# Optimization experiments

Measured on AMD Instinct MI355X. Metric: run time of the kernel, lower is better.

## Reference

```python
"""Hybrid YOCO-style decoder trunk: DEPTH//2 chunked causal gMLP (spatial-gating) layers, then DEPTH-DEPTH//2 multi-head latent attention layers that all read one shared K/V.

Shared K/V: the compressed latent, the rotary key, and the per-head keys and values are computed once from the residual stream after the last gMLP layer.
Conditioning: every sub-layer (and the shared K/V path) is modulated by an adaLN shift/scale, and each residual add uses an adaLN gate from c.

Inputs:  x (BATCH, SEQ, D_MODEL) float32, c (BATCH, D_MODEL) float32, plus the weights.
Output:  (BATCH, SEQ, D_MODEL).
"""
import jax, jax.numpy as jnp
from jax import lax

D_MODEL = 2048
BATCH = 4
SEQ = 8192
DEPTH = 4

N_A_LAYERS = DEPTH // 2
N_B_LAYERS = DEPTH - N_A_LAYERS
GM_WIDTH = 2 * D_MODEL
GM_GROUPS = 16
GM_GROUP_DIM = GM_WIDTH // GM_GROUPS
CHUNK = 128
N_HEADS = 16
QK_NOPE_DIM = 128
QK_ROPE_DIM = 64
V_HEAD_DIM = 128
Q_LORA_RANK = 512
KV_LORA_RANK = 512
ATTN_WIDTH = N_HEADS * V_HEAD_DIM
ROPE_THETA = 10000.0
Q_BLOCK = 128
EPS = 1e-6


def rms_norm(x, g):
    xf = x.astype(jnp.float32)
    y = xf * lax.rsqrt(jnp.mean(xf * xf, axis=-1, keepdims=True) + EPS)
    return (y * g.astype(jnp.float32)).astype(x.dtype)


def layer_norm(x, g, b):
    xf = x.astype(jnp.float32)
    mu = jnp.mean(xf, axis=-1, keepdims=True)
    xc = xf - mu
    y = xc * lax.rsqrt(jnp.mean(xc * xc, axis=-1, keepdims=True) + EPS)
    return (y * g.astype(jnp.float32) + b.astype(jnp.float32)).astype(x.dtype)


def ada_mod(c, w, b):
    return (jax.nn.silu(c) @ w + b)[:, None, :]


def rope_tables(seq_len):
    pos = jnp.arange(seq_len, dtype=jnp.float32)
    inv_freq = ROPE_THETA ** (-jnp.arange(0, QK_ROPE_DIM, 2, dtype=jnp.float32) / QK_ROPE_DIM)
    ang = pos[:, None] * inv_freq[None, :]
    return jnp.cos(ang), jnp.sin(ang)


def apply_rope(x, cos, sin):
    xf = x.astype(jnp.float32)
    x1, x2 = jnp.split(xf, 2, axis=-1)
    return jnp.concatenate([x1 * cos - x2 * sin, x2 * cos + x1 * sin], axis=-1).astype(x.dtype)


def gmlp_mixer(h, w_in, ln_g, ln_b, w_s, b_s, w_out):
    B, S, _ = h.shape
    u, v, z = jnp.split(h @ w_in, 3, axis=-1)
    u = jax.nn.gelu(u)
    v = layer_norm(jax.nn.gelu(v), ln_g, ln_b)
    causal = jnp.tril(jnp.ones((CHUNK, CHUNK), dtype=bool))
    ws = jnp.where(causal, w_s, 0.0).astype(v.dtype)
    vc = v.reshape(B, S // CHUNK, CHUNK, GM_GROUPS, GM_GROUP_DIM)
    mixed = jnp.einsum('gts,bnsgc->bntgc', ws, vc) + b_s.T[None, None, :, :, None].astype(v.dtype)
    y = u * mixed.reshape(B, S, GM_WIDTH) * jax.nn.silu(z)
    return y @ w_out


def mla_shared_kv(h, w_dkv, g_kva, w_ukv, g_kn, g_kr, cos, sin):
    B, S, _ = h.shape
    c_kv, k_r = jnp.split(h @ w_dkv, [KV_LORA_RANK], axis=-1)
    c_kv = rms_norm(c_kv, g_kva)
    kv = (c_kv @ w_ukv).reshape(B, S, N_HEADS, QK_NOPE_DIM + V_HEAD_DIM)
    k_nope, v = jnp.split(kv, [QK_NOPE_DIM], axis=-1)
    k_nope = rms_norm(k_nope, g_kn)
    k_rope = apply_rope(rms_norm(k_r, g_kr), cos, sin)
    return k_nope, k_rope, v


def causal_block_attention(q_nope, q_rope, k_nope, k_rope, v):
    B, S, H, _ = q_nope.shape
    nb = S // Q_BLOCK
    scale = (QK_NOPE_DIM + QK_ROPE_DIM) ** -0.5
    qn = q_nope.reshape(B, nb, Q_BLOCK, H, QK_NOPE_DIM).transpose(1, 0, 2, 3, 4)
    qr = q_rope.reshape(B, nb, Q_BLOCK, H, QK_ROPE_DIM).transpose(1, 0, 2, 3, 4)
    k_pos = jnp.arange(S)

    def block(args):
        qn_b, qr_b, i = args
        s = (jnp.einsum('bqhd,bkhd->bhqk', qn_b, k_nope)
             + jnp.einsum('bqhr,bkr->bhqk', qr_b, k_rope)).astype(jnp.float32) * scale
        q_pos = i * Q_BLOCK + jnp.arange(Q_BLOCK)
        s = jnp.where(k_pos[None, :] <= q_pos[:, None], s, -jnp.inf)
        p = jax.nn.softmax(s, axis=-1).astype(v.dtype)
        return jnp.einsum('bhqk,bkhd->bqhd', p, v)

    o = lax.map(block, (qn, qr, jnp.arange(nb)))
    return o.transpose(1, 0, 2, 3, 4).reshape(B, S, H, V_HEAD_DIM)


def mla_mixer(h, k_nope, k_rope, v, w_in, g_qa, w_uq, g_qn, g_qr, w_out, cos, sin):
    B, S, _ = h.shape
    c_q, z = jnp.split(h @ w_in, [Q_LORA_RANK], axis=-1)
    q = (rms_norm(c_q, g_qa) @ w_uq).reshape(B, S, N_HEADS, QK_NOPE_DIM + QK_ROPE_DIM)
    q_nope, q_rope = jnp.split(q, [QK_NOPE_DIM], axis=-1)
    q_nope = rms_norm(q_nope, g_qn)
    q_rope = apply_rope(rms_norm(q_rope, g_qr), cos[:, None, :], sin[:, None, :])
    o = causal_block_attention(q_nope, q_rope, k_nope, k_rope, v)
    y = o.reshape(B, S, ATTN_WIDTH) * jax.nn.silu(z)
    return y @ w_out


def setup_inputs(seed: int = 0) -> dict:
    key = jax.random.key(seed)
    ks = iter(jax.random.split(key, 32))
    D = D_MODEL

    def nrm(shape, std):
        return std * jax.random.normal(next(ks), shape, jnp.float32)

    return {
        "x": nrm((BATCH, SEQ, D), 1.0),
        "c": nrm((BATCH, D), 1.0),
        "ada_w": nrm((DEPTH, D, 3 * D), 0.5 * D ** -0.5),
        "ada_b": nrm((DEPTH, 3 * D), 0.02),
        "norm_g": 1.0 + nrm((DEPTH, D), 0.02),
        "a_w_in": nrm((N_A_LAYERS, D, 3 * GM_WIDTH), D ** -0.5),
        "a_ln_g": 1.0 + nrm((N_A_LAYERS, GM_WIDTH), 0.02),
        "a_ln_b": nrm((N_A_LAYERS, GM_WIDTH), 0.02),
        "a_w_s": nrm((N_A_LAYERS, GM_GROUPS, CHUNK, CHUNK), CHUNK ** -0.5),
        "a_b_s": 1.0 + nrm((N_A_LAYERS, GM_GROUPS, CHUNK), 0.1),
        "a_w_out": nrm((N_A_LAYERS, GM_WIDTH, D), GM_WIDTH ** -0.5),
        "kv_ada_w": nrm((D, 2 * D), 0.5 * D ** -0.5),
        "kv_ada_b": nrm((2 * D,), 0.02),
        "kv_norm_g": 1.0 + nrm((D,), 0.02),
        "kv_w_dkv": nrm((D, KV_LORA_RANK + QK_ROPE_DIM), D ** -0.5),
        "kv_g_kva": 1.0 + nrm((KV_LORA_RANK,), 0.02),
        "kv_w_ukv": nrm((KV_LORA_RANK, N_HEADS * (QK_NOPE_DIM + V_HEAD_DIM)), KV_LORA_RANK ** -0.5),
        "kv_g_kn": 1.0 + nrm((QK_NOPE_DIM,), 0.02),
        "kv_g_kr": 1.0 + nrm((QK_ROPE_DIM,), 0.02),
        "b_w_in": nrm((N_B_LAYERS, D, Q_LORA_RANK + ATTN_WIDTH), D ** -0.5),
        "b_g_qa": 1.0 + nrm((N_B_LAYERS, Q_LORA_RANK), 0.02),
        "b_w_uq": nrm((N_B_LAYERS, Q_LORA_RANK, N_HEADS * (QK_NOPE_DIM + QK_ROPE_DIM)), Q_LORA_RANK ** -0.5),
        "b_g_qn": 1.0 + nrm((N_B_LAYERS, QK_NOPE_DIM), 0.02),
        "b_g_qr": 1.0 + nrm((N_B_LAYERS, QK_ROPE_DIM), 0.02),
        "b_w_out": nrm((N_B_LAYERS, ATTN_WIDTH, D), ATTN_WIDTH ** -0.5),
    }


def reference(x, c, ada_w, ada_b, norm_g, a_w_in, a_ln_g, a_ln_b, a_w_s, a_b_s, a_w_out,
              kv_ada_w, kv_ada_b, kv_norm_g, kv_w_dkv, kv_g_kva, kv_w_ukv, kv_g_kn, kv_g_kr,
              b_w_in, b_g_qa, b_w_uq, b_g_qn, b_g_qr, b_w_out):
    cos, sin = rope_tables(x.shape[1])
    k_nope = k_rope = v = None
    for i in range(DEPTH):
        if i == N_A_LAYERS:
            kv_shift, kv_scale = jnp.split(ada_mod(c, kv_ada_w, kv_ada_b), 2, axis=-1)
            h_kv = rms_norm(x, kv_norm_g) * (1.0 + kv_scale) + kv_shift
            k_nope, k_rope, v = mla_shared_kv(h_kv, kv_w_dkv, kv_g_kva, kv_w_ukv, kv_g_kn, kv_g_kr, cos, sin)
        shift, scale, gate = jnp.split(ada_mod(c, ada_w[i], ada_b[i]), 3, axis=-1)
        h = rms_norm(x, norm_g[i]) * (1.0 + scale) + shift
        if i < N_A_LAYERS:
            out = gmlp_mixer(h, a_w_in[i], a_ln_g[i], a_ln_b[i], a_w_s[i], a_b_s[i], a_w_out[i])
        else:
            j = i - N_A_LAYERS
            out = mla_mixer(h, k_nope, k_rope, v, b_w_in[j], b_g_qa[j], b_w_uq[j], b_g_qn[j],
                            b_g_qr[j], b_w_out[j], cos, sin)
        x = x + gate * out
    return x
```

## Files before the change

### kernel.hip

```cpp
#include <hip/hip_runtime.h>
#include <hip/hip_cooperative_groups.h>
#include <cstdio>
#include <cstdint>
namespace cg = cooperative_groups;

#ifndef PHSEL
#define PHSEL 0xFFFF
#endif
#ifndef REP_ATTN
#define REP_ATTN 1
#endif
#ifndef REP_MIX
#define REP_MIX 1
#endif
#ifndef REP_AIN
#define REP_AIN 1
#endif
#ifndef REP_GEMM
#define REP_GEMM 1
#endif
#ifndef REP_LIGHT
#define REP_LIGHT 1
#endif
#ifndef MK_SINGLE
// ... 606 lines not shown
                u32x2 w = {cvt_pk_bf16(o[0], o[1]), cvt_pk_bf16(o[2], o[3])};
                *(u32x2*)(h2 + (size_t)row * DM + k) = w;
            }
        }
    }
}

__device__ __forceinline__ void phase_mix(const int TID, const int BID, unsigned char* shm, bf16_t* P, const bf16_t* GVT, const float* stats, const bf16_t* ws16, const float* b_s, const float* ln_g, const float* ln_b, const bool ident) {
    constexpr int LD = 136;
    bf16_t* VTl = (bf16_t*)shm;
    bf16_t* WsL = (bf16_t*)(shm + 256 * LD * 2);
    float* st = (float*)(shm + 256 * LD * 2 + 128 * LD * 2);
    const int tid = TID, lane = tid & 63, wid = tid >> 6, l15 = lane & 15, l4 = lane >> 4;
    for (int chunk = BID; chunk < T / 128; chunk += gridDim.x) {
        const int t0 = chunk * 128;
        __syncthreads();
        if (tid < 128) {
            const f32x4* sp = (const f32x4*)(stats + (size_t)(t0 + tid) * 64);
            float s = 0.f, ss = 0.f;
#pragma unroll
            for (int i = 0; i < 16; ++i) { const f32x4 v = sp[i]; s += v[0] + v[2]; ss += v[1] + v[3]; }
            const float mean = s * (1.0f / 4096.0f);
            const float var = ss * (1.0f / 4096.0f) - mean * mean;
            st[2 * tid] = mean; st[2 * tid + 1] = rsqrtf(fmaxf(var, 0.f) + EPS);
        }
        __syncthreads();
        for (int g = 0; g < 16; ++g) {
#pragma unroll
            for (int i = 0; i < 4; ++i) {
                const int id = tid + 512 * i, t = id >> 4, s8 = (id & 15) * 8;
                *(u32x4*)(WsL + t * LD + s8) = *(const u32x4*)(ws16 + ((size_t)g * 128 + t) * 128 + s8);
            }
#pragma unroll
            for (int i = 0; i < 8; ++i) {
                const int id = tid + 512 * i, c = id >> 4, s8 = (id & 15) * 8;
                const u32x4 raw = *(const u32x4*)(GVT + (size_t)(g * 256 + c) * T + t0 + s8);
                const float gg = ln_g[g * 256 + c], bb = ln_b[g * 256 + c];
                float r[8];
#pragma unroll
                for (int q = 0; q < 4; ++q) { r[2 * q] = bflo(raw[q]); r[2 * q + 1] = bfhi(raw[q]); }
#pragma unroll
                for (int q = 0; q < 4; ++q) {
                    const f32x4 mr = *(const f32x4*)(st + 2 * (s8 + 2 * q));
                    r[2 * q] = (r[2 * q] - mr[0]) * mr[1] * gg + bb;
                    r[2 * q + 1] = (r[2 * q + 1] - mr[2]) * mr[3] * gg + bb;
                }
                *(u32x4*)(VTl + c * LD + s8) = pack8f(r);
            }
            __syncthreads();
            f32x4 acc[2][8];
#pragma unroll
            for (int cb = 0; cb < 2; ++cb)
#pragma unroll
                for (int tb = 0; tb < 8; ++tb) acc[cb][tb] = (f32x4){0.f, 0.f, 0.f, 0.f};
#pragma unroll
            for (int ks = 0; ks < 4; ++ks) {
                bf16x8 vf[2];
#pragma unroll
                for (int cb = 0; cb < 2; ++cb) vf[cb] = *(const bf16x8*)(VTl + (wid * 32 + cb * 16 + l15) * LD + ks * 32 + l4 * 8);
#pragma unroll
                for (int tb = 0; tb < 8; ++tb) {
                    if (tb >= 2 * ks) {
                        const bf16x8 wf = *(const bf16x8*)(WsL + (tb * 16 + l15) * LD + ks * 32 + l4 * 8);
#pragma unroll
                        for (int cb = 0; cb < 2; ++cb) acc[cb][tb] = __builtin_amdgcn_mfma_f32_16x16x32_bf16(vf[cb], wf, acc[cb][tb], 0, 0, 0);
                    }
                }
            }
            __syncthreads();
            {
                bf16_t* OutL = (bf16_t*)shm;
#pragma unroll
                for (int tb = 0; tb < 8; ++tb) {
                    const int t = tb * 16 + l15;
                    const float bs = b_s[g * 128 + t];
#pragma unroll
                    for (int cb = 0; cb < 2; ++cb) {
                        const f32x4 a = acc[cb][tb];
                        u32x2 o = {cvt_pk_bf16(a[0] + bs, a[1] + bs), cvt_pk_bf16(a[2] + bs, a[3] + bs)};
                        *(u32x2*)(OutL + t * 264 + wid * 32 + cb * 16 + l4 * 4) = o;
                    }
                }
                __syncthreads();
#pragma unroll
                for (int i = 0; i < 8; ++i) {
                    const int id = tid + 512 * i, blk = id >> 10, t = (id >> 3) & 127, c8 = (id & 7) * 8;
                    bf16_t* pp = P + ((size_t)(g * 4 + blk) * T + t0 + t) * 64 + c8;
                    const u32x4 pv = *(const u32x4*)pp;
                    const u32x4 mv = *(const u32x4*)(OutL + t * 264 + blk * 64 + c8);
                    u32x4 o;
#pragma unroll
                    for (int q = 0; q < 4; ++q) o[q] = ident ? (pv[q] | (mv[q] & 0u)) : cvt_pk_bf16(bflo(pv[q]) * bflo(mv[q]), bfhi(pv[q]) * bfhi(mv[q]));
                    *(u32x4*)pp = o;
                }
            }
            __syncthreads();
        }
    }
}

__device__ __forceinline__ void phase_kpost(const int TID, const int BID, bf16_t* KN, const float* KRAW, bf16_t* KROPE, const float* g_kn, const float* g_kr, const float* cosT, const float* sinT, const bool ident) {
    const int lane = TID & 63, wid = TID >> 6;
    const int gw = BID * 8 + wid, nw = gridDim.x * 8;
    {
        const int sub = lane >> 4, l16 = lane & 15;
        const f32x4 ga = *(const f32x4*)(g_kn + l16 * 8), gb = *(const f32x4*)(g_kn + l16 * 8 + 4);
        const size_t nrows = (size_t)T * 16;
        for (size_t r0 = (size_t)gw * 4 + sub; r0 < nrows; r0 += (size_t)nw * 16) {
            u32x4 raw[4];
#pragma unroll
            for (int u = 0; u < 4; ++u) { const size_t r = r0 + (size_t)u * nw * 4; if (r < nrows) raw[u] = *(const u32x4*)(KN + r * 128 + l16 * 8); }
#pragma unroll
            for (int u = 0; u < 4; ++u) {
                const size_t r = r0 + (size_t)u * nw * 4;
                float v[8]; float ss = 0.f;
#pragma unroll
                for (int q = 0; q < 4; ++q) { v[2 * q] = bflo(raw[u][q]); v[2 * q + 1] = bfhi(raw[u][q]); ss += v[2 * q] * v[2 * q] + v[2 * q + 1] * v[2 * q + 1]; }
                ss += __shfl_xor(ss, 1); ss += __shfl_xor(ss, 2); ss += __shfl_xor(ss, 4); ss += __shfl_xor(ss, 8);
                const float rs = rsqrtf((ss + EPS * 128.0f) * (1.0f / 128.0f));
#pragma unroll
                for (int e = 0; e < 8; ++e) v[e] = v[e] * rs * (e < 4 ? ga[e & 3] : gb[e & 3]);
                if (r < nrows) *(u32x4*)(KN + r * 128 + l16 * 8) = ident ? raw[u] : pack8f(v);
            }
        }
    }
    {
        const float gk = g_kr[lane];
        for (int t0 = gw; t0 < T; t0 += nw * 4) {
            float xs[4];
#pragma unroll
            for (int u = 0; u < 4; ++u) { const int t = t0 + u * nw; xs[u] = t < T ? KRAW[(size_t)t * 64 + lane] : 0.f; }
#pragma unroll
            for (int u = 0; u < 4; ++u) {
                const int t = t0 + u * nw;
                const float x = xs[u];
                float ss = x * x;
#pragma unroll
                for (int o = 32; o >= 1; o >>= 1) ss += __shfl_xor(ss, o);
                const float y = x * rsqrtf((ss + EPS * 64.0f) * (1.0f / 64.0f)) * gk;
                const float other = __shfl_xor(y, 32);
                const int pos = t & (SEQ - 1), i = lane & 31;
                if (t < T) {
                    const float c = cosT[pos * 32 + i], s = sinT[pos * 32 + i];
                    const float o = lane < 32 ? (y * c - other * s) : (y * c + other * s);
                    KROPE[(size_t)t * 64 + lane] = (bf16_t)(cvt_pk_bf16(o, 0.f) & 0xffffu);
                }
            }
        }
    }
}

__device__ __forceinline__ void phase_attn(const int TID, const int BID, unsigned char* shm, const bf16_t* Q, const bf16_t* KN, const bf16_t* KR, const bf16_t* VT, const bf16_t* Zs, bf16_t* Y,
                                           const float* g_qn, const float* g_qr, const float* cosT, const float* sinT) {
    constexpr int KROWB = 400, VROWB = 144, KBYTES = 64 * KROWB, BUFB = KBYTES + 128 * VROWB;
    const int tid = TID, wid = __builtin_amdgcn_readfirstlane(tid >> 6), lane = tid & 63, lq = lane & 31, hi = lane >> 5;
    const int kn_r = tid >> 4, kn_c = tid & 15;
    const int kr_r = tid >> 3, kr_c = tid & 7;
    const int v_r = tid >> 3, v_c = tid & 7;
    const unsigned koff = kn_r * 2048 + kn_c * 8, roff = kr_r * 64 + kr_c * 8, voff = (unsigned)v_r * T + v_c * 8;
    const int kfrag = lq * KROWB + hi * 16;
    const int vfrag = KBYTES + lq * VROWB + hi * 16;
    for (int item = BID; item < 1024; item += gridDim.x) {
        const int bh = item >> 4, pr = item & 15, b = bh >> 4, h = bh & 15;
        const int tokb = b * SEQ;
        for (int half = 0; half < 2; ++half) {
            const int qb = half == 0 ? (31 - pr) : pr;
            const int q0 = qb * 256, nt = 4 * (qb + 1);
            int lqo = lq, hio = hi; asm volatile("" : "+v"(lqo), "+v"(hio));
            const int qrow = q0 + wid * 32 + lq;
            const int qrow_o = q0 + wid * 32 + lqo;
            bf16x8 qf[12];
            {
                const bf16_t* qp = Q + (size_t)(tokb + qrow_o) * 3072 + h * 192 + hio * 8;
#pragma unroll
                for (int ks = 0; ks < 12; ++ks) qf[ks] = *(const bf16x8*)(qp + ks * 16);
                float ssn = 0.f, ssr = 0.f;
#pragma unroll
                for (int ks = 0; ks < 12; ++ks)
#pragma unroll
                    for (int j = 0; j < 8; ++j) { const float v = bf2f((unsigned short)qf[ks][j]); if (ks < 8) ssn += v * v; else ssr += v * v; }
                ssn = x32_sum(ssn); ssr = x32_sum(ssr);
                const float rn = rsqrtf((ssn + EPS * 128.0f) * (1.0f / 128.0f)) * QSCALE;
                const float rr = rsqrtf((ssr + EPS * 64.0f) * (1.0f / 64.0f));
#pragma unroll
                for (int ks = 0; ks < 8; ++ks) {
                    const f32x4 ga = *(const f32x4*)(g_qn + ks * 16 + hio * 8), gb = *(const f32x4*)(g_qn + ks * 16 + hio * 8 + 4);
                    float r[8];
#pragma unroll
                    for (int j = 0; j < 8; ++j) r[j] = bf2f((unsigned short)qf[ks][j]) * rn * (j < 4 ? ga[j & 3] : gb[j & 3]);
                    const u32x4 o = pack8f(r);
                    qf[ks] = *(const bf16x8*)&o;
                }
#pragma unroll
                for (int kk = 0; kk < 2; ++kk) {
                    const int i0 = 16 * kk + 8 * hio;
                    float r1[8], r2[8];
#pragma unroll
                    for (int j = 0; j < 8; ++j) {
                        const float x1 = bf2f((unsigned short)qf[8 + kk][j]) * rr * g_qr[i0 + j];
                        const float x2 = bf2f((unsigned short)qf[10 + kk][j]) * rr * g_qr[32 + i0 + j];
                        const float c = cosT[qrow_o * 32 + i0 + j], s = sinT[qrow_o * 32 + i0 + j];
                        r1[j] = (x1 * c - x2 * s) * QSCALE; r2[j] = (x2 * c + x1 * s) * QSCALE;
                    }
                    const u32x4 o1 = pack8f(r1), o2 = pack8f(r2);
                    qf[8 + kk] = *(const bf16x8*)&o1; qf[10 + kk] = *(const bf16x8*)&o2;
                }
            }
            f32x16 O[4];
#pragma unroll
            for (int d = 0; d < 4; ++d)
#pragma unroll
                for (int r = 0; r < 16; ++r) O[d][r] = 0.f;
            float m_run = 0.f, l_run = 0.f; bool mz = true;
            u32x4 st0, st1, st2, st3, st4;
#define ATT_ISSUE_K(t_) do { const size_t tok0 = (size_t)tokb + (size_t)(t_) * 64; \
                const bf16_t* knb = uniform_ptr(KN + tok0 * 2048 + h * 128); const bf16_t* krb = uniform_ptr(KR + tok0 * 64); \
                st0 = *(const u32x4*)(knb + koff); \
                st1 = *(const u32x4*)(knb + koff + 32 * 2048); \
                st2 = *(const u32x4*)(krb + roff); } while (0)
#define ATT_ISSUE_V(t_) do { const size_t tok0 = (size_t)tokb + (size_t)(t_) * 64; \
                const bf16_t* vtb = uniform_ptr(VT + (size_t)(h * 128) * T + tok0); \
                st3 = *(const u32x4*)(vtb + voff); \
                st4 = *(const u32x4*)(vtb + voff + 64 * T); } while (0)
#define ATT_WRITE(buf_) do { unsigned char* bp = shm + (buf_) * BUFB; \
                *(u32x4*)(bp + kn_r * KROWB + kn_c * 16) = st0; \
                *(u32x4*)(bp + (kn_r + 32) * KROWB + kn_c * 16) = st1; \
                *(u32x4*)(bp + kr_r * KROWB + 256 + kr_c * 16) = st2; \
                *(u32x4*)(bp + KBYTES + v_r * VROWB + v_c * 16) = st3; \
                *(u32x4*)(bp + KBYTES + (v_r + 64) * VROWB + v_c * 16) = st4; } while (0)
            __syncthreads();
            ATT_ISSUE_K(0); ATT_ISSUE_V(0);
            ATT_WRITE(0);
            __syncthreads();
            for (int t = 0; t < nt; ++t) {
                const bool has_next = (t + 1 < nt);
                const int rel = t - (nt - 4);
                const bool active = rel <= (wid >> 1);
                const unsigned char* bp = shm + (t & 1) * BUFB;
                bf16x8 pf[4];
#define SB_() __builtin_amdgcn_sched_barrier(0)
#define LDKH_(dst, h_, ks0_) do { _Pragma("unroll") for (int j_ = 0; j_ < 4; ++j_) dst[j_] = *(const bf16x8*)(bp + kfrag + (h_) * 12800 + ((ks0_) + j_) * 32); } while (0)
#define MMH_(S_, src, ks0_) do { _Pragma("unroll") for (int j_ = 0; j_ < 4; ++j_) S_ = __builtin_amdgcn_mfma_f32_32x32x16_bf16(src[j_], qf[(ks0_) + j_], S_, 0, 0, 0); } while (0)
#define LDVK_(dst, kk_) do { _Pragma("unroll") for (int j_ = 0; j_ < 4; ++j_) dst[j_] = *(const bf16x8*)(bp + vfrag + j_ * 4608 + (kk_) * 32); } while (0)
#define MMVK_(src, kk_) do { _Pragma("unroll") for (int j_ = 0; j_ < 4; ++j_) O[j_] = __builtin_amdgcn_mfma_f32_32x32x16_bf16(src[j_], pf[kk_], O[j_], 0, 0, 0); } while (0)
#define EXPR_(S_, r0_, r1_) do { _Pragma("unroll") for (int r_ = (r0_); r_ < (r1_); ++r_) { S_[r_] = __builtin_amdgcn_exp2f(S_[r_]); ps += S_[r_]; } } while (0)
#define PACK_(S_, k0_) do { u32x4 a_ = {cvt_pk_bf16(S_[0], S_[1]), cvt_pk_bf16(S_[2], S_[3]), cvt_pk_bf16(S_[4], S_[5]), cvt_pk_bf16(S_[6], S_[7])}; \
                        u32x4 b_ = {cvt_pk_bf16(S_[8], S_[9]), cvt_pk_bf16(S_[10], S_[11]), cvt_pk_bf16(S_[12], S_[13]), cvt_pk_bf16(S_[14], S_[15])}; \
                        pf[k0_] = *(const bf16x8*)&a_; pf[(k0_) + 1] = *(const bf16x8*)&b_; } while (0)
#define HALFPRE_(S_, koff_, EXTRA_) do { \
                        if (rel >= 0) { const int dq = qrow - t * 64 - 4 * hi - (koff_); float ninf_; asm volatile("v_mov_b32 %0, 0xff800000" : "=v"(ninf_)); \
                            _Pragma("unroll") for (int r_ = 0; r_ < 16; ++r_) { const int c_ = (r_ & 3) + 8 * (r_ >> 2); if (c_ > dq) S_[r_] = ninf_; } } \
                        float mx = S_[0]; \
                        _Pragma("unroll") for (int r_ = 1; r_ < 16; ++r_) mx = fmaxf(mx, S_[r_]); \
                        mx = x32_max(mx); \
                        const bool first_ = (t == 0) && ((koff_) == 0); \
                        const bool viol = (mx > 12.0f) || (first_ && mx < -64.0f); \
                        const bool fast = mz && (__builtin_amdgcn_ballot_w64(viol) == 0ull); \
                        if (!fast) { \
                            mz = false; \
                            const float mn = first_ ? mx : fmaxf(m_run, mx); \
                            const float alpha = first_ ? 1.0f : __builtin_amdgcn_exp2f(m_run - mn); \
                            m_run = mn; l_run *= alpha; EXTRA_ \
                            _Pragma("unroll") for (int r_ = 0; r_ < 16; ++r_) S_[r_] -= mn; \
                            _Pragma("unroll") for (int d_ = 0; d_ < 4; ++d_) _Pragma("unroll") for (int r_ = 0; r_ < 16; ++r_) O[d_][r_] *= alpha; \
                        } } while (0)
                f32x16 S1;
                float ps = 0.f;
                bf16x8 fc[4];
                if (active) {
                    f32x16 S0;
#pragma unroll
                    for (int r = 0; r < 16; ++r) { S0[r] = 0.f; S1[r] = 0.f; }
                    bf16x8 fa[4], fb[4];
                    LDKH_(fa, 0, 0); SB_();
                    LDKH_(fb, 0, 4); SB_(); MMH_(S0, fa, 0); SB_();
                    LDKH_(fa, 0, 8); SB_(); MMH_(S0, fb, 4); SB_();
                    LDKH_(fb, 1, 0); SB_(); MMH_(S0, fa, 8); SB_();
                    LDKH_(fa, 1, 4); SB_(); MMH_(S1, fb, 0); HALFPRE_(S0, 0, ); SB_();
                    LDKH_(fb, 1, 8); SB_(); MMH_(S1, fa, 4); EXPR_(S0, 0, 8); SB_();
                    LDVK_(fc, 0); SB_(); MMH_(S1, fb, 8); EXPR_(S0, 8, 16); SB_();
                    PACK_(S0, 0);
                }
                if (has_next) { ATT_ISSUE_K(t + 1); ATT_ISSUE_V(t + 1); }
                if (active) {
                    bf16x8 fb[4];
#define RESC_P0_ { ps *= alpha; { u32x4 w_ = *(const u32x4*)&pf[1]; \
                        _Pragma("unroll") for (int q_ = 0; q_ < 4; ++q_) w_[q_] = cvt_pk_bf16(bflo(w_[q_]) * alpha, bfhi(w_[q_]) * alpha); pf[1] = *(const bf16x8*)&w_; } }
                    LDVK_(fb, 1); SB_(); MMVK_(fc, 0); HALFPRE_(S1, 32, RESC_P0_); SB_();
#undef RESC_P0_
                    LDVK_(fc, 2); SB_(); MMVK_(fb, 1); EXPR_(S1, 0, 16); SB_();
                    PACK_(S1, 2);
                    l_run += ps;
                    LDVK_(fb, 3); SB_(); MMVK_(fc, 2); SB_();
                    MMVK_(fb, 3); SB_();
                }
#undef SB_
#undef LDKH_
#undef MMH_
#undef LDVK_
#undef MMVK_
#undef EXPR_
#undef PACK_
#undef HALFPRE_
                if (has_next) ATT_WRITE((t + 1) & 1);
                __syncthreads();
            }
#undef ATT_ISSUE_K
#undef ATT_ISSUE_V
#undef ATT_WRITE
            const float lt = x32_sum(l_run);
            const float inv = 1.0f / lt;
            int lqe = lq, hie = hi; asm volatile("" : "+v"(lqe), "+v"(hie));
            const size_t yoff = (size_t)(tokb + q0 + wid * 32 + lqe) * 2048 + h * 128 + 4 * hie;
            const bf16_t* zp = Zs + yoff; bf16_t* yp = Y + yoff;
#pragma unroll
            for (int db = 0; db < 4; ++db)
#pragma unroll
                for (int g4 = 0; g4 < 4; ++g4) {
                    bf16_t* pp = yp + db * 32 + g4 * 8;
                    const u32x2 zv = *(const u32x2*)(zp + db * 32 + g4 * 8);
                    u32x2 o = {cvt_pk_bf16(O[db][4 * g4 + 0] * inv * bflo(zv[0]), O[db][4 * g4 + 1] * inv * bfhi(zv[0])),
                               cvt_pk_bf16(O[db][4 * g4 + 2] * inv * bflo(zv[1]), O[db][4 * g4 + 3] * inv * bfhi(zv[1]))};
                    *(u32x2*)pp = o;
                }
        }
    }
}

enum { PH_PREP = 0, PH_NORM_A0, PH_AIN0, PH_MIX0, PH_AOUT0, PH_NORM_A1, PH_AIN1, PH_MIX1, PH_AOUT1, PH_NORM_KV, PH_DKV_BIN0, PH_UKV_UQ0, PH_KPOST, PH_ATTN0, PH_BOUT0,
       PH_NORM_B1, PH_BIN1, PH_UQ1, PH_ATTN1, PH_BOUT1, NPH };
#if REP_GEMM == 2
#define RG_(x) x, x,
#else
#define RG_(x) x,
#endif
#if REP_AIN == 2
#define RI_(x) x, x,
#else
#define RI_(x) x,
#endif
#if REP_MIX == 2
#define RM_(x) x, (x) | 0x80,
#else
#define RM_(x) x,
#endif
#if REP_ATTN == 2
#define RA_(x) x, x,
#else
#define RA_(x) x,
#endif
#if REP_LIGHT == 2
#define RL_(x) x, x,
#else
#define RL_(x) x,
#endif
__device__ const int g_seq[] = { RL_(PH_PREP) RL_(PH_NORM_A0) RI_(PH_AIN0) RM_(PH_MIX0) RG_(PH_AOUT0) RL_(PH_NORM_A1) RI_(PH_AIN1) RM_(PH_MIX1) PH_AOUT1, RL_(PH_NORM_KV) RG_(PH_DKV_BIN0) RG_(PH_UKV_UQ0)
                                           RM_(PH_KPOST) RA_(PH_ATTN0) PH_BOUT0, RL_(PH_NORM_B1) RG_(PH_BIN1) RG_(PH_UQ1) RA_(PH_ATTN1) PH_BOUT1 };
constexpr int NSEQ = (int)(sizeof(g_seq) / sizeof(int));

__global__ void __launch_bounds__(512, 2) mega(Params p) {
    extern __shared__ __attribute__((aligned(16))) unsigned char shm[];
    LAS unsigned char* lds = (LAS unsigned char*)shm;
    const int wid_s = __builtin_amdgcn_readfirstlane((int)(threadIdx.x >> 6));
    for (int pi = p.ph_lo; pi < p.ph_hi; ++pi) {
        const int phv = g_seq[pi]; const int ph = phv & 0x7f; const bool ident = (phv & 0x80) != 0;
        int lane_; asm volatile("v_mbcnt_lo_u32_b32 %0, -1, 0\n\tv_mbcnt_hi_u32_b32 %0, -1, %0" : "=v"(lane_));
        int TID = wid_s * 64 + lane_, BID = blockIdx.x; unsigned long long zoff_ = 0; asm volatile("" : "+s"(zoff_)); unsigned char* ws = p.ws + zoff_;
        asm volatile("" : "+v"(TID), "+s"(BID));
        const float* mod = (const float*)(ws + WS_MOD);
        const float* kvmod = (const float*)(ws + WS_KVMOD);
        const float* cosT = (const float*)(ws + WS_COS);
        const float* sinT = (const float*)(ws + WS_SIN);
        switch (ph) {
#if PHSEL & 1
        case PH_PREP: phase_prep(TID, BID, p, ws, shm); break;
#endif
#if PHSEL & 2
        case PH_NORM_A0: case PH_NORM_A1: case PH_NORM_B1: {
            const int l = ph == PH_NORM_A0 ? 0 : (ph == PH_NORM_A1 ? 1 : 3);
            const float* x = l == 0 ? p.in[I_X] : p.out;
            const float* m = mod + (size_t)l * 4 * 6144;
            phase_norm(TID, BID, x, p.in[I_NORM_G] + l * DM, m, m + 2048, 6144, (bf16_t*)(ws + WA_H), nullptr, nullptr, nullptr, 0, nullptr);
        } break;
#endif
#if PHSEL & 4
        case PH_NORM_KV: {
            const float* m = mod + (size_t)2 * 4 * 6144;
            phase_norm(TID, BID, p.out, p.in[I_NORM_G] + 2 * DM, m, m + 2048, 6144, (bf16_t*)(ws + WB_H), p.in[I_KV_NORM_G], kvmod, kvmod + 2048, 4096, (bf16_t*)(ws + WB_HKV));
        } break;
#endif
#if PHSEL & 8
        case PH_AIN0: case PH_AIN1: {
            const int l = ph == PH_AIN0 ? 0 : 1;
            const bf16_t* W = (const bf16_t*)(ws + WS_WINA) + (size_t)l * 12288 * 2048;
            EpiUZ E{(bf16_t*)(ws + WA_P)};
            run_gemm(TID, BID, lds, (const bf16_t*)(ws + WA_H), W, T, 8192, 2048, E);
            EpiGVT E2{(bf16_t*)(ws + WA_GVT), (float*)(ws + WA_STATS)};
            run_gemm(TID, BID, lds, W + (size_t)8192 * 2048, (const bf16_t*)(ws + WA_H), 4096, T, 2048, E2);
        } break;
#endif
#if PHSEL & 16
        case PH_MIX0: case PH_MIX1: {
            const int l = ph == PH_MIX0 ? 0 : 1;
            phase_mix(TID, BID, shm, (bf16_t*)(ws + WA_P), (const bf16_t*)(ws + WA_GVT), (const float*)(ws + WA_STATS), (const bf16_t*)(ws + WS_WS16) + (size_t)l * 16 * 128 * 128, p.in[I_A_B_S] + l * 16 * 128,
                      p.in[I_A_LN_G] + l * GMW, p.in[I_A_LN_B] + l * GMW, ident);
        } break;
#endif
#if PHSEL & 32
        case PH_AOUT0: case PH_AOUT1: case PH_BOUT0: case PH_BOUT1: {
            const int l = ph == PH_AOUT0 ? 0 : (ph == PH_AOUT1 ? 1 : (ph == PH_BOUT0 ? 2 : 3));
            const float* xin = l == 0 ? p.in[I_X] : p.out;
            EpiRes E{xin, p.out, mod + (size_t)l * 4 * 6144 + 4096, 6144};
            const bf16_t* A = l < 2 ? (const bf16_t*)(ws + WA_P) : (const bf16_t*)(ws + WB_Y);
            const bf16_t* Bt = l < 2 ? (const bf16_t*)(ws + WS_WOUTA) + (size_t)l * 2048 * 4096 : (const bf16_t*)(ws + WS_WOUTB) + (size_t)(l - 2) * 2048 * 2048;
            run_gemm(TID, BID, lds, A, Bt, T, 2048, l < 2 ? 4096 : 2048, E, l < 2);
        } break;
#endif
#if PHSEL & 64
        case PH_DKV_BIN0: case PH_BIN1: {
            if (ph == PH_DKV_BIN0) {
                EpiLat<0> E{(bf16_t*)(ws + WB_CKV), (float*)(ws + WB_SSQKV), (float*)(ws + WB_KRAW), nullptr};
                run_gemm(TID, BID, lds, (const bf16_t*)(ws + WB_HKV), (const bf16_t*)(ws + WS_WDKV), T, 768, 2048, E);
            }
            const int j = ph == PH_DKV_BIN0 ? 0 : 1;
            EpiLat<1> E{(bf16_t*)(ws + WB_CQ), (float*)(ws + WB_SSQQ), nullptr, (bf16_t*)(ws + WB_Z)};
            run_gemm(TID, BID, lds, (const bf16_t*)(ws + WB_H), (const bf16_t*)(ws + WS_WINB) + (size_t)j * 2560 * 2048, T, 2560, 2048, E);
        } break;
#endif
#if PHSEL & 128
        case PH_UKV_UQ0: case PH_UQ1: {
            if (ph == PH_UKV_UQ0) {
                EpiScaled E{(bf16_t*)(ws + WB_KN), 2048, (const float*)(ws + WB_SSQKV)};
                run_gemm(TID, BID, lds, (const bf16_t*)(ws + WB_CKV), (const bf16_t*)(ws + WS_WKN), T, 2048, 512, E);
                EpiVT E2{(bf16_t*)(ws + WB_VT), (const float*)(ws + WB_SSQKV)};
                run_gemm(TID, BID, lds, (const bf16_t*)(ws + WS_WV), (const bf16_t*)(ws + WB_CKV), 2048, T, 512, E2);
            }
            const int j = ph == PH_UKV_UQ0 ? 0 : 1;
            EpiScaled E{(bf16_t*)(ws + WB_Q), 3072, (const float*)(ws + WB_SSQQ)};
            run_gemm(TID, BID, lds, (const bf16_t*)(ws + WB_CQ), (const bf16_t*)(ws + WS_WUQ) + (size_t)j * 3072 * 512, T, 3072, 512, E);
        } break;
#endif
#if PHSEL & 256
        case PH_KPOST:
            phase_kpost(TID, BID, (bf16_t*)(ws + WB_KN), (const float*)(ws + WB_KRAW), (bf16_t*)(ws + WB_KROPE), p.in[I_KV_G_KN], p.in[I_KV_G_KR], cosT, sinT, ident);
            break;
#endif
#if PHSEL & 512
        case PH_ATTN0: case PH_ATTN1: {
            const int j = ph == PH_ATTN0 ? 0 : 1;
            phase_attn(TID, BID, shm, (const bf16_t*)(ws + WB_Q), (const bf16_t*)(ws + WB_KN), (const bf16_t*)(ws + WB_KROPE), (const bf16_t*)(ws + WB_VT), (const bf16_t*)(ws + WB_Z), (bf16_t*)(ws + WB_Y),
                       p.in[I_B_G_QN] + j * 128, p.in[I_B_G_QR] + j * 64, cosT, sinT);
        } break;
#endif
        default: break;
        }
        if (pi + 1 < p.ph_hi) {
            if (pi == p.ph_lo) cg::this_grid().sync();
            else grid_bar((unsigned*)(p.ws + WS_BAR), (unsigned)(pi - p.ph_lo), TID, BID);
        }
    }
}

// ... 30 lines not shown
```

Measured before the change: 10.33 ms.

## Software-pipeline MLA attention with direct global-to-LDS loads and swizzled layout

Replaces the register-staged double-buffered K/V copy in the attention phase with global_load_lds DMA into a triple-buffered K ring and a double-buffered V, using an XOR-swizzled LDS layout instead of padded rows. The loop is restructured so QK^T for the next tile is computed while softmax and PV run on the current tile's scores. This is meant to hide load latency and softmax cost behind MFMA work and to cut VGPR pressure from staging registers. In exchange it holds two score tiles live, adds a full vmcnt wait each step, and its masking and rescale logic is more intricate.

Result: no change. 10.28 ms (-0.6%).

```diff
diff --git a/kernel.hip b/kernel.hip
--- a/kernel.hip
+++ b/kernel.hip
@@ -782,14 +782,29 @@
 
 __device__ __forceinline__ void phase_attn(const int TID, const int BID, unsigned char* shm, const bf16_t* Q, const bf16_t* KN, const bf16_t* KR, const bf16_t* VT, const bf16_t* Zs, bf16_t* Y,
                                            const float* g_qn, const float* g_qr, const float* cosT, const float* sinT) {
-    constexpr int KROWB = 400, VROWB = 144, KBYTES = 64 * KROWB, BUFB = KBYTES + 128 * VROWB;
+    constexpr int KBYTES = 64 * 384, VBYTES = 128 * 128, VBASE = 3 * KBYTES;
     const int tid = TID, wid = __builtin_amdgcn_readfirstlane(tid >> 6), lane = tid & 63, lq = lane & 31, hi = lane >> 5;
-    const int kn_r = tid >> 4, kn_c = tid & 15;
-    const int kr_r = tid >> 3, kr_c = tid & 7;
-    const int v_r = tid >> 3, v_c = tid & 7;
-    const unsigned koff = kn_r * 2048 + kn_c * 8, roff = kr_r * 64 + kr_c * 8, voff = (unsigned)v_r * T + v_c * 8;
-    const int kfrag = lq * KROWB + hi * 16;
-    const int vfrag = KBYTES + lq * VROWB + hi * 16;
+    unsigned ksrc[3]; bool krope[3]; unsigned vsrc[2];
+#pragma unroll
+    for (int i = 0; i < 3; ++i) {
+        const int p = (wid * 3 + i) * 64 + lane, r = p / 24, cs = p - r * 24;
+        const int c = (cs & ~7) | ((cs & 7) ^ ((r >> 1) & 7));
+        krope[i] = c >= 16;
+        ksrc[i] = krope[i] ? (unsigned)(r * 64 + (c - 16) * 8) : (unsigned)(r * 2048 + c * 8);
+    }
+#pragma unroll
+    for (int i = 0; i < 2; ++i) {
+        const int p = (wid * 2 + i) * 64 + lane, r = p >> 3, cs = p & 7;
+        const int c = cs ^ ((r >> 1) & 7);
+        vsrc[i] = (unsigned)r * T + c * 8;
+    }
+    int kfr[4], vfr[4];
+    {
+        const int x = (lq >> 1) & 7;
+#pragma unroll
+        for (int j = 0; j < 4; ++j) { kfr[j] = lq * 384 + 16 * ((2 * j + hi) ^ x); vfr[j] = lq * 128 + 16 * ((2 * j + hi) ^ x); }
+    }
+    LAS unsigned char* ldsb = (LAS unsigned char*)shm;
     for (int item = BID; item < 1024; item += gridDim.x) {
         const int bh = item >> 4, pr = item & 15, b = bh >> 4, h = bh & 15;
         const int tokb = b * SEQ;
@@ -842,102 +857,108 @@
 #pragma unroll
                 for (int r = 0; r < 16; ++r) O[d][r] = 0.f;
             float m_run = 0.f, l_run = 0.f; bool mz = true;
-            u32x4 st0, st1, st2, st3, st4;
-#define ATT_ISSUE_K(t_) do { const size_t tok0 = (size_t)tokb + (size_t)(t_) * 64; \
-                const bf16_t* knb = uniform_ptr(KN + tok0 * 2048 + h * 128); const bf16_t* krb = uniform_ptr(KR + tok0 * 64); \
-                st0 = *(const u32x4*)(knb + koff); \
-                st1 = *(const u32x4*)(knb + koff + 32 * 2048); \
-                st2 = *(const u32x4*)(krb + roff); } while (0)
-#define ATT_ISSUE_V(t_) do { const size_t tok0 = (size_t)tokb + (size_t)(t_) * 64; \
-                const bf16_t* vtb = uniform_ptr(VT + (size_t)(h * 128) * T + tok0); \
-                st3 = *(const u32x4*)(vtb + voff); \
-                st4 = *(const u32x4*)(vtb + voff + 64 * T); } while (0)
-#define ATT_WRITE(buf_) do { unsigned char* bp = shm + (buf_) * BUFB; \
-                *(u32x4*)(bp + kn_r * KROWB + kn_c * 16) = st0; \
-                *(u32x4*)(bp + (kn_r + 32) * KROWB + kn_c * 16) = st1; \
-                *(u32x4*)(bp + kr_r * KROWB + 256 + kr_c * 16) = st2; \
-                *(u32x4*)(bp + KBYTES + v_r * VROWB + v_c * 16) = st3; \
-                *(u32x4*)(bp + KBYTES + (v_r + 64) * VROWB + v_c * 16) = st4; } while (0)
+#define ATT_DMA(t_, buf_) do { const size_t tok0 = (size_t)tokb + (size_t)(t_) * 64; \
+                const bf16_t* knb = uniform_ptr(KN + tok0 * 2048 + h * 128); const bf16_t* krb = uniform_ptr(KR + tok0 * 64); const bf16_t* vtb = uniform_ptr(VT + (size_t)(h * 128) * T + tok0); \
+                _Pragma("unroll") for (int i_ = 0; i_ < 3; ++i_) { const bf16_t* g_ = (krope[i_] ? krb : knb) + ksrc[i_]; \
+                    __builtin_amdgcn_global_load_lds((const unsigned*)g_, (LAS unsigned*)(ldsb + (buf_) * KBYTES + (wid * 3 + i_) * 1024), 16, 0, 0); } \
+                _Pragma("unroll") for (int i_ = 0; i_ < 2; ++i_) { const bf16_t* g_ = vtb + vsrc[i_]; \
+                    __builtin_amdgcn_global_load_lds((const unsigned*)g_, (LAS unsigned*)(ldsb + VBASE + (buf_) * VBYTES + (wid * 2 + i_) * 1024), 16, 0, 0); } } while (0)
+#define SB_() __builtin_amdgcn_sched_barrier(0)
+#define LDKG_(ks_) do { f[0] = *(const bf16x8*)(kpn + kfr[(ks_) & 3] + ((ks_) / 4) * 128); f[1] = *(const bf16x8*)(kpn + kfr[(ks_) & 3] + 12288 + ((ks_) / 4) * 128); } while (0)
+#define MMKG_(Sa_, Sb_, ks_) do { Sa_ = __builtin_amdgcn_mfma_f32_32x32x16_bf16(f[0], qf[ks_], Sa_, 0, 0, 0); Sb_ = __builtin_amdgcn_mfma_f32_32x32x16_bf16(f[1], qf[ks_], Sb_, 0, 0, 0); } while (0)
+#define LDVK_(dst, kk_) do { _Pragma("unroll") for (int j_ = 0; j_ < 4; ++j_) dst[j_] = *(const bf16x8*)(vp + vfr[kk_] + j_ * 4096); } while (0)
+#define MMVK_(src, kk_) do { _Pragma("unroll") for (int j_ = 0; j_ < 4; ++j_) O[j_] = __builtin_amdgcn_mfma_f32_32x32x16_bf16(src[j_], pf[kk_], O[j_], 0, 0, 0); } while (0)
+#define LDV2_(dst, kk_, dp_) do { dst[0] = *(const bf16x8*)(vp + vfr[kk_] + (2 * (dp_)) * 4096); dst[1] = *(const bf16x8*)(vp + vfr[kk_] + (2 * (dp_) + 1) * 4096); } while (0)
+#define MMV2_(src, kk_, dp_) do { O[2 * (dp_)] = __builtin_amdgcn_mfma_f32_32x32x16_bf16(src[0], pf[kk_], O[2 * (dp_)], 0, 0, 0); O[2 * (dp_) + 1] = __builtin_amdgcn_mfma_f32_32x32x16_bf16(src[1], pf[kk_], O[2 * (dp_) + 1], 0, 0, 0); } while (0)
+#define EXPR_(S_, r0_, r1_) do { _Pragma("unroll") for (int r_ = (r0_); r_ < (r1_); ++r_) { S_[r_] = __builtin_amdgcn_exp2f(S_[r_]); ps += S_[r_]; } } while (0)
+#define ATT_STEP(Sc0_, Sc1_, Sn0_, Sn1_) do { \
+                const int rel = t - (nt - 4); \
+                if (t + 2 < nt) ATT_DMA(t + 2, kb2); \
+                if (rel <= (wid >> 1)) { \
+                    const unsigned char* kpn = shm + kb1 * KBYTES; const unsigned char* vp = shm + VBASE + kb0 * VBYTES; \
+                    bf16x8 f[2]; float ps = 0.f; \
+                    _Pragma("unroll") for (int r_ = 0; r_ < 16; ++r_) { Sn0_[r_] = 0.f; Sn1_[r_] = 0.f; } \
+                    LDKG_(0); SB_(); \
+                    MMKG_(Sn0_, Sn1_, 0); LDKG_(1); \
+                    if (rel >= 0) { const int dq = qrow - t * 64 - 4 * hi; float ninf_; asm volatile("v_mov_b32 %0, 0xff800000" : "=v"(ninf_)); \
+                        _Pragma("unroll") for (int r_ = 0; r_ < 16; ++r_) { const int c_ = (r_ & 3) + 8 * (r_ >> 2); if (c_ > dq) Sc0_[r_] = ninf_; if (c_ + 32 > dq) Sc1_[r_] = ninf_; } } \
+                    SB_(); \
+                    MMKG_(Sn0_, Sn1_, 1); LDKG_(2); \
+                    float mx = fmaxf(Sc0_[0], Sc1_[0]); \
+                    _Pragma("unroll") for (int r_ = 1; r_ < 16; ++r_) mx = fmaxf(mx, fmaxf(Sc0_[r_], Sc1_[r_])); \
+                    SB_(); \
+                    MMKG_(Sn0_, Sn1_, 2); LDKG_(3); \
+                    mx = x32_max(mx); \
+                    const bool fast = mz && (__builtin_amdgcn_ballot_w64((mx > 12.0f) || (t == 0 && mx < -64.0f)) == 0ull); \
+                    if (!fast) { \
+                        mz = false; \
+                        const float mn = (t == 0) ? mx : fmaxf(m_run, mx); \
+                        const float alpha = (t == 0) ? 1.0f : __builtin_amdgcn_exp2f(m_run - mn); \
+                        m_run = mn; l_run *= alpha; \
+                        _Pragma("unroll") for (int r_ = 0; r_ < 16; ++r_) { Sc0_[r_] -= mn; Sc1_[r_] -= mn; } \
+                        _Pragma("unroll") for (int d_ = 0; d_ < 4; ++d_) _Pragma("unroll") for (int r_ = 0; r_ < 16; ++r_) O[d_][r_] *= alpha; \
+                    } \
+                    SB_(); \
+                    MMKG_(Sn0_, Sn1_, 3); LDKG_(4); EXPR_(Sc0_, 0, 4); SB_(); \
+                    MMKG_(Sn0_, Sn1_, 4); LDKG_(5); EXPR_(Sc0_, 4, 8); SB_(); \
+                    MMKG_(Sn0_, Sn1_, 5); LDKG_(6); EXPR_(Sc0_, 8, 12); SB_(); \
+                    MMKG_(Sn0_, Sn1_, 6); LDKG_(7); EXPR_(Sc0_, 12, 16); SB_(); \
+                    MMKG_(Sn0_, Sn1_, 7); LDKG_(8); EXPR_(Sc1_, 0, 4); SB_(); \
+                    MMKG_(Sn0_, Sn1_, 8); LDKG_(9); EXPR_(Sc1_, 4, 8); SB_(); \
+                    MMKG_(Sn0_, Sn1_, 9); LDKG_(10); EXPR_(Sc1_, 8, 12); SB_(); \
+                    MMKG_(Sn0_, Sn1_, 10); LDKG_(11); EXPR_(Sc1_, 12, 16); SB_(); \
+                    bf16x8 pf[4]; \
+                    MMKG_(Sn0_, Sn1_, 11); \
+                    { u32x4 a_ = {cvt_pk_bf16(Sc0_[0], Sc0_[1]), cvt_pk_bf16(Sc0_[2], Sc0_[3]), cvt_pk_bf16(Sc0_[4], Sc0_[5]), cvt_pk_bf16(Sc0_[6], Sc0_[7])}; \
+                      u32x4 b_ = {cvt_pk_bf16(Sc0_[8], Sc0_[9]), cvt_pk_bf16(Sc0_[10], Sc0_[11]), cvt_pk_bf16(Sc0_[12], Sc0_[13]), cvt_pk_bf16(Sc0_[14], Sc0_[15])}; \
+                      u32x4 c_ = {cvt_pk_bf16(Sc1_[0], Sc1_[1]), cvt_pk_bf16(Sc1_[2], Sc1_[3]), cvt_pk_bf16(Sc1_[4], Sc1_[5]), cvt_pk_bf16(Sc1_[6], Sc1_[7])}; \
+                      u32x4 d_ = {cvt_pk_bf16(Sc1_[8], Sc1_[9]), cvt_pk_bf16(Sc1_[10], Sc1_[11]), cvt_pk_bf16(Sc1_[12], Sc1_[13]), cvt_pk_bf16(Sc1_[14], Sc1_[15])}; \
+                      pf[0] = *(const bf16x8*)&a_; pf[1] = *(const bf16x8*)&b_; pf[2] = *(const bf16x8*)&c_; pf[3] = *(const bf16x8*)&d_; } \
+                    l_run += ps; \
+                    SB_(); \
+                    bf16x8 va[2], vb[2]; \
+                    LDV2_(va, 0, 0); SB_(); \
+                    LDV2_(vb, 0, 1); SB_(); MMV2_(va, 0, 0); SB_(); \
+                    LDV2_(va, 1, 0); SB_(); MMV2_(vb, 0, 1); SB_(); \
+                    LDV2_(vb, 1, 1); SB_(); MMV2_(va, 1, 0); SB_(); \
+                    LDV2_(va, 2, 0); SB_(); MMV2_(vb, 1, 1); SB_(); \
+                    LDV2_(vb, 2, 1); SB_(); MMV2_(va, 2, 0); SB_(); \
+                    LDV2_(va, 3, 0); SB_(); MMV2_(vb, 2, 1); SB_(); \
+                    LDV2_(vb, 3, 1); SB_(); MMV2_(va, 3, 0); SB_(); \
+                    MMV2_(vb, 3, 1); SB_(); \
+                } \
+                asm volatile("s_waitcnt vmcnt(0)" ::: "memory"); \
+                __syncthreads(); \
+                { const int k_ = kb0; kb0 = kb1; kb1 = kb2; kb2 = k_; } \
+                ++t; } while (0)
             __syncthreads();
-            ATT_ISSUE_K(0); ATT_ISSUE_V(0);
-            ATT_WRITE(0);
+            ATT_DMA(0, 0); ATT_DMA(1, 1);
+            asm volatile("s_waitcnt vmcnt(0)" ::: "memory");
             __syncthreads();
-            for (int t = 0; t < nt; ++t) {
-                const bool has_next = (t + 1 < nt);
-                const int rel = t - (nt - 4);
-                const bool active = rel <= (wid >> 1);
-                const unsigned char* bp = shm + (t & 1) * BUFB;
-                bf16x8 pf[4];
-#define SB_() __builtin_amdgcn_sched_barrier(0)
-#define LDKH_(dst, h_, ks0_) do { _Pragma("unroll") for (int j_ = 0; j_ < 4; ++j_) dst[j_] = *(const bf16x8*)(bp + kfrag + (h_) * 12800 + ((ks0_) + j_) * 32); } while (0)
-#define MMH_(S_, src, ks0_) do { _Pragma("unroll") for (int j_ = 0; j_ < 4; ++j_) S_ = __builtin_amdgcn_mfma_f32_32x32x16_bf16(src[j_], qf[(ks0_) + j_], S_, 0, 0, 0); } while (0)
-#define LDVK_(dst, kk_) do { _Pragma("unroll") for (int j_ = 0; j_ < 4; ++j_) dst[j_] = *(const bf16x8*)(bp + vfrag + j_ * 4608 + (kk_) * 32); } while (0)
-#define MMVK_(src, kk_) do { _Pragma("unroll") for (int j_ = 0; j_ < 4; ++j_) O[j_] = __builtin_amdgcn_mfma_f32_32x32x16_bf16(src[j_], pf[kk_], O[j_], 0, 0, 0); } while (0)
-#define EXPR_(S_, r0_, r1_) do { _Pragma("unroll") for (int r_ = (r0_); r_ < (r1_); ++r_) { S_[r_] = __builtin_amdgcn_exp2f(S_[r_]); ps += S_[r_]; } } while (0)
-#define PACK_(S_, k0_) do { u32x4 a_ = {cvt_pk_bf16(S_[0], S_[1]), cvt_pk_bf16(S_[2], S_[3]), cvt_pk_bf16(S_[4], S_[5]), cvt_pk_bf16(S_[6], S_[7])}; \
-                        u32x4 b_ = {cvt_pk_bf16(S_[8], S_[9]), cvt_pk_bf16(S_[10], S_[11]), cvt_pk_bf16(S_[12], S_[13]), cvt_pk_bf16(S_[14], S_[15])}; \
-                        pf[k0_] = *(const bf16x8*)&a_; pf[(k0_) + 1] = *(const bf16x8*)&b_; } while (0)
-#define HALFPRE_(S_, koff_, EXTRA_) do { \
-                        if (rel >= 0) { const int dq = qrow - t * 64 - 4 * hi - (koff_); float ninf_; asm volatile("v_mov_b32 %0, 0xff800000" : "=v"(ninf_)); \
-                            _Pragma("unroll") for (int r_ = 0; r_ < 16; ++r_) { const int c_ = (r_ & 3) + 8 * (r_ >> 2); if (c_ > dq) S_[r_] = ninf_; } } \
-                        float mx = S_[0]; \
-                        _Pragma("unroll") for (int r_ = 1; r_ < 16; ++r_) mx = fmaxf(mx, S_[r_]); \
-                        mx = x32_max(mx); \
-                        const bool first_ = (t == 0) && ((koff_) == 0); \
-                        const bool viol = (mx > 12.0f) || (first_ && mx < -64.0f); \
-                        const bool fast = mz && (__builtin_amdgcn_ballot_w64(viol) == 0ull); \
-                        if (!fast) { \
-                            mz = false; \
-                            const float mn = first_ ? mx : fmaxf(m_run, mx); \
-                            const float alpha = first_ ? 1.0f : __builtin_amdgcn_exp2f(m_run - mn); \
-                            m_run = mn; l_run *= alpha; EXTRA_ \
-                            _Pragma("unroll") for (int r_ = 0; r_ < 16; ++r_) S_[r_] -= mn; \
-                            _Pragma("unroll") for (int d_ = 0; d_ < 4; ++d_) _Pragma("unroll") for (int r_ = 0; r_ < 16; ++r_) O[d_][r_] *= alpha; \
-                        } } while (0)
-                f32x16 S1;
-                float ps = 0.f;
-                bf16x8 fc[4];
-                if (active) {
-                    f32x16 S0;
-#pragma unroll
-                    for (int r = 0; r < 16; ++r) { S0[r] = 0.f; S1[r] = 0.f; }
-                    bf16x8 fa[4], fb[4];
-                    LDKH_(fa, 0, 0); SB_();
-                    LDKH_(fb, 0, 4); SB_(); MMH_(S0, fa, 0); SB_();
-                    LDKH_(fa, 0, 8); SB_(); MMH_(S0, fb, 4); SB_();
-                    LDKH_(fb, 1, 0); SB_(); MMH_(S0, fa, 8); SB_();
-                    LDKH_(fa, 1, 4); SB_(); MMH_(S1, fb, 0); HALFPRE_(S0, 0, ); SB_();
-                    LDKH_(fb, 1, 8); SB_(); MMH_(S1, fa, 4); EXPR_(S0, 0, 8); SB_();
-                    LDVK_(fc, 0); SB_(); MMH_(S1, fb, 8); EXPR_(S0, 8, 16); SB_();
-                    PACK_(S0, 0);
-                }
-                if (has_next) { ATT_ISSUE_K(t + 1); ATT_ISSUE_V(t + 1); }
-                if (active) {
-                    bf16x8 fb[4];
-#define RESC_P0_ { ps *= alpha; { u32x4 w_ = *(const u32x4*)&pf[1]; \
-                        _Pragma("unroll") for (int q_ = 0; q_ < 4; ++q_) w_[q_] = cvt_pk_bf16(bflo(w_[q_]) * alpha, bfhi(w_[q_]) * alpha); pf[1] = *(const bf16x8*)&w_; } }
-                    LDVK_(fb, 1); SB_(); MMVK_(fc, 0); HALFPRE_(S1, 32, RESC_P0_); SB_();
-#undef RESC_P0_
-                    LDVK_(fc, 2); SB_(); MMVK_(fb, 1); EXPR_(S1, 0, 16); SB_();
-                    PACK_(S1, 2);
-                    l_run += ps;
-                    LDVK_(fb, 3); SB_(); MMVK_(fc, 2); SB_();
-                    MMVK_(fb, 3); SB_();
-                }
+            f32x16 SA0, SA1, SB0, SB1;
+            int kb0 = 0, kb1 = 1, kb2 = 2, t = 0;
+            {
+                const unsigned char* kpn = shm;
+                bf16x8 f[2];
+#pragma unroll
+                for (int r = 0; r < 16; ++r) { SA0[r] = 0.f; SA1[r] = 0.f; }
+#pragma unroll
+                for (int ks = 0; ks < 12; ++ks) { LDKG_(ks); MMKG_(SA0, SA1, ks); }
+            }
+            while (t < nt) {
+                ATT_STEP(SA0, SA1, SB0, SB1);
+                ATT_STEP(SB0, SB1, SA0, SA1);
+            }
+#undef ATT_STEP
 #undef SB_
-#undef LDKH_
-#undef MMH_
+#undef LDKG_
+#undef MMKG_
 #undef LDVK_
 #undef MMVK_
+#undef LDV2_
+#undef MMV2_
 #undef EXPR_
-#undef PACK_
-#undef HALFPRE_
-                if (has_next) ATT_WRITE((t + 1) & 1);
-                __syncthreads();
-            }
-#undef ATT_ISSUE_K
-#undef ATT_ISSUE_V
-#undef ATT_WRITE
+#undef ATT_DMA
             const float lt = x32_sum(l_run);
             const float inv = 1.0f / lt;
             int lqe = lq, hie = hi; asm volatile("" : "+v"(lqe), "+v"(hie));
```
